# Optimization experiments

Hardware: AMD Instinct MI355X
Metric: run time of the kernel (lower is better)

## Reference

```python
import math
import jax
import jax.numpy as jnp
from jax import lax
import numpy as np

D_MODEL = 2048
BATCH = 1
SEQ = 16384
DEPTH = 4

MEM_LEN = 256
EPS = 1e-6
DN_HEADS = 8
DN_DK = 128
DN_DV = 128
DN_CONV = 4
DN_CHUNK = 64
SWA_HEADS = 8
SWA_KV_HEADS = 2
SWA_DH = 64
WINDOW = 128
SB_HEADS = 4
SB_DH = 128
SB_BLOCK = 128
X_HEADS = 4
X_DH = 128
D_FF = 4096
FFN_CONV = 3
N_BRANCH = 3

DN_QK_WIDTH = DN_HEADS * DN_DK
DN_WIDTH = DN_HEADS * DN_DV
SWA_WIDTH = SWA_HEADS * SWA_DH
SWA_KV_WIDTH = SWA_KV_HEADS * SWA_DH
SB_WIDTH = SB_HEADS * SB_DH
X_WIDTH = X_HEADS * X_DH
IN_SIZES = (2 * DN_QK_WIDTH + DN_WIDTH, DN_WIDTH, DN_HEADS, DN_HEADS, SWA_WIDTH, 2 * SWA_KV_WIDTH, 3 * SB_WIDTH, N_BRANCH * D_MODEL)
IN_COLS = sum(IN_SIZES)


def rmsnorm(x, g):
    xf = x.astype(jnp.float32)
    y = xf * lax.rsqrt(jnp.mean(xf * xf, axis=-1, keepdims=True) + EPS)
    return (y * g.astype(jnp.float32)).astype(x.dtype)


def l2norm(x):
    xf = x.astype(jnp.float32)
    return xf * lax.rsqrt(jnp.sum(xf * xf, axis=-1, keepdims=True) + EPS)


def causal_dwconv(x, w):
    width = w.shape[0]
    seq = x.shape[1]
    xp = jnp.pad(x, ((0, 0), (width - 1, 0), (0, 0)))
    out = xp[:, 0:seq] * w[0]
    for i in range(1, width):
        out = out + xp[:, i:i + seq] * w[i]
    return out


def split_cols(t, sizes):
    offsets = [int(o) for o in np.cumsum(sizes)[:-1]]
    return jnp.split(t, offsets, axis=-1)


def alibi_slopes(n):
    return jnp.exp2(-8.0 * (jnp.arange(n, dtype=jnp.float32) + 1.0) / n)


def gated_delta_rule(q, k, v, g, beta):
    bsz, seq, heads, dk = q.shape
    dv = v.shape[-1]
    c = DN_CHUNK
    n = seq // c
    f32 = jnp.float32

    def chunks(t):
        return t.astype(f32).reshape(bsz, n, c, heads, -1).transpose(0, 1, 3, 2, 4)

    qc = chunks(q) * (dk ** -0.5)
    kc = chunks(k)
    vc = chunks(v)
    gc = jnp.cumsum(g.astype(f32).reshape(bsz, n, c, heads).transpose(0, 1, 3, 2), axis=-1)
    bc = beta.astype(f32).reshape(bsz, n, c, heads).transpose(0, 1, 3, 2)[..., None]
    causal = jnp.tril(jnp.ones((c, c), dtype=bool))
    strict = jnp.tril(jnp.ones((c, c), dtype=bool), -1)
    diff = gc[..., :, None] - gc[..., None, :]
    decay = jnp.where(causal, jnp.exp(jnp.where(causal, diff, 0.0)), 0.0)
    kb = kc * bc
    kk = jnp.einsum('bnhid,bnhjd->bnhij', kb, kc) * decay
    t_mat = jnp.eye(c, dtype=f32) + jnp.where(strict, kk, 0.0)
    u = lax.linalg.triangular_solve(t_mat, vc * bc, left_side=True, lower=True, unit_diagonal=True)
    w = lax.linalg.triangular_solve(t_mat, kb * jnp.exp(gc)[..., None], left_side=True, lower=True, unit_diagonal=True)
    qk = jnp.einsum('bnhid,bnhjd->bnhij', qc, kc) * decay
    q_dec = qc * jnp.exp(gc)[..., None]
    k_dec = kc * jnp.exp(gc[..., -1:] - gc)[..., None]
    g_last = jnp.exp(gc[..., -1])

    def step(state, xs):
        qk_n, qd_n, kd_n, u_n, w_n, gl_n = xs
        v_new = u_n - jnp.einsum('bhcd,bhde->bhce', w_n, state)
        o = jnp.einsum('bhcd,bhde->bhce', qd_n, state) + jnp.einsum('bhij,bhje->bhie', qk_n, v_new)
        state = state * gl_n[..., None, None] + jnp.einsum('bhcd,bhce->bhde', kd_n, v_new)
        return state, o

    xs = tuple(jnp.moveaxis(t, 1, 0) for t in (qk, q_dec, k_dec, u, w, g_last))
    state0 = jnp.zeros((bsz, heads, dk, dv), f32)
    _, o = lax.scan(step, state0, xs)
    return o.transpose(1, 0, 3, 2, 4).reshape(bsz, seq, heads, dv)


def sliding_window_gqa(q, k, v, sinks):
    bsz, seq = q.shape[:2]
    n = seq // WINDOW
    grp = SWA_HEADS // SWA_KV_HEADS
    qb = q.reshape(bsz, n, WINDOW, SWA_KV_HEADS, grp, SWA_DH)

    def band(t):
        tb = t.reshape(bsz, n, WINDOW, SWA_KV_HEADS, SWA_DH)
        prev = jnp.pad(tb, ((0, 0), (1, 0), (0, 0), (0, 0), (0, 0)))[:, :-1]
        return jnp.concatenate([prev, tb], axis=2)

    kb = band(k)
    vb = band(v)
    s = jnp.einsum('bnqhgd,bnkhd->bnhgqk', qb, kb).astype(jnp.float32) * (SWA_DH ** -0.5)
    qi = jnp.arange(WINDOW)[:, None]
    kj = jnp.arange(2 * WINDOW)[None, :]
    dist = qi + WINDOW - kj
    blk = jnp.arange(n)[:, None, None]
    valid = (dist >= 0) & (dist < WINDOW) & (blk * WINDOW + kj - WINDOW >= 0)
    slopes = alibi_slopes(SWA_HEADS).reshape(SWA_KV_HEADS, grp)[:, :, None, None]
    s = s - slopes * dist.astype(jnp.float32)
    s = jnp.where(valid[None, :, None, None], s, -jnp.inf)
    sink = sinks.astype(jnp.float32).reshape(SWA_KV_HEADS, grp)[:, :, None, None]
    m = jnp.maximum(jnp.max(s, axis=-1, keepdims=True), sink)
    p = jnp.exp(s - m)
    p = p / (jnp.sum(p, axis=-1, keepdims=True) + jnp.exp(sink - m))
    o = jnp.einsum('bnhgqk,bnkhd->bnqhgd', p.astype(vb.dtype), vb)
    return o.reshape(bsz, seq, SWA_WIDTH)


def stick_breaking_attention(q, k, v):
    bsz, seq, heads, dh = q.shape
    n = seq // SB_BLOCK
    f32 = jnp.float32
    tri_incl = jnp.tril(jnp.ones((SB_BLOCK, SB_BLOCK), f32))
    tri_blocks = jnp.tril(jnp.ones((n, n), f32), -1)
    scale = dh ** -0.5
    outs = []
    for i in range(n):
        nk = i + 1
        length = nk * SB_BLOCK
        q_blk = q[:, i * SB_BLOCK:(i + 1) * SB_BLOCK]
        k_blk = k[:, :length]
        v_blk = v[:, :length]
        z = jnp.einsum('bqhd,bshd->bhqs', q_blk, k_blk).astype(f32) * scale
        qpos = i * SB_BLOCK + jnp.arange(SB_BLOCK)
        valid = jnp.arange(length)[None, :] < qpos[:, None]
        zm = jnp.where(valid, z, -jnp.inf)
        l = jax.nn.log_sigmoid(-zm).reshape(bsz, heads, SB_BLOCK, nk, SB_BLOCK)
        rev_in = jnp.einsum('bhqnj,js->bhqns', l, tri_incl)
        after = jnp.einsum('bhqm,mn->bhqn', jnp.sum(l, axis=-1), tri_blocks[:nk, :nk])
        rev = (rev_in + after[..., None]).reshape(bsz, heads, SB_BLOCK, length)
        a = jnp.exp(zm + rev)
        outs.append(jnp.einsum('bhqs,bshd->bqhd', a.astype(v.dtype), v_blk))
    o = jnp.concatenate(outs, axis=1)
    return o.reshape(bsz, seq, heads * dh)


def hybrid_mixer(xn, w_in, dn_conv, dn_a_log, dn_dt_bias, dn_norm, swa_sinks, w_br_dn, w_br_swa, w_br_sb, w_o):
    bsz, seq, _ = xn.shape
    proj = xn @ w_in
    dn_qkv, dn_z, dn_a, dn_b, swa_q, swa_kv, sb_qkv, gates = split_cols(proj, IN_SIZES)
    dn_qkv = jax.nn.silu(causal_dwconv(dn_qkv, dn_conv))
    q, k, v = split_cols(dn_qkv, (DN_QK_WIDTH, DN_QK_WIDTH, DN_WIDTH))
    q = l2norm(q.reshape(bsz, seq, DN_HEADS, DN_DK))
    k = l2norm(k.reshape(bsz, seq, DN_HEADS, DN_DK))
    v = v.reshape(bsz, seq, DN_HEADS, DN_DV)
    g = -jnp.exp(dn_a_log.astype(jnp.float32)) * jax.nn.softplus(dn_a.astype(jnp.float32) + dn_dt_bias.astype(jnp.float32))
    beta = jax.nn.sigmoid(dn_b.astype(jnp.float32))
    o_dn = gated_delta_rule(q, k, v, g, beta)
    o_dn = rmsnorm(o_dn, dn_norm) * jax.nn.silu(dn_z.reshape(bsz, seq, DN_HEADS, DN_DV).astype(jnp.float32))
    y_dn = o_dn.reshape(bsz, seq, DN_WIDTH).astype(xn.dtype)
    swa_k, swa_v = split_cols(swa_kv, (SWA_KV_WIDTH, SWA_KV_WIDTH))
    y_swa = sliding_window_gqa(swa_q.reshape(bsz, seq, SWA_HEADS, SWA_DH), swa_k.reshape(bsz, seq, SWA_KV_HEADS, SWA_DH), swa_v.reshape(bsz, seq, SWA_KV_HEADS, SWA_DH), swa_sinks)
    sb_q, sb_k, sb_v = split_cols(sb_qkv, (SB_WIDTH, SB_WIDTH, SB_WIDTH))
    y_sb = stick_breaking_attention(sb_q.reshape(bsz, seq, SB_HEADS, SB_DH), sb_k.reshape(bsz, seq, SB_HEADS, SB_DH), sb_v.reshape(bsz, seq, SB_HEADS, SB_DH))
    gate = jax.nn.sigmoid(gates).reshape(bsz, seq, N_BRANCH, D_MODEL)
    merged = gate[:, :, 0] * (y_dn @ w_br_dn) + gate[:, :, 1] * (y_swa @ w_br_swa) + gate[:, :, 2] * (y_sb @ w_br_sb)
    return merged @ w_o


def memory_cross_attention(hn, mem_n, w_xq, w_xkv, w_xo):
    bsz, seq, _ = hn.shape
    q = (hn @ w_xq).reshape(bsz, seq, X_HEADS, X_DH)
    kv = (mem_n @ w_xkv).reshape(bsz, mem_n.shape[1], 2, X_HEADS, X_DH)
    s = jnp.einsum('bqhd,bmhd->bhqm', q, kv[:, :, 0]).astype(jnp.float32) * (X_DH ** -0.5)
    p = jax.nn.softmax(s, axis=-1)
    o = jnp.einsum('bhqm,bmhd->bqhd', p.astype(kv.dtype), kv[:, :, 1])
    return o.reshape(bsz, seq, X_WIDTH) @ w_xo


def conv_ffn(hn, w_up, ffn_conv, w_down):
    up = causal_dwconv(hn @ w_up, ffn_conv)
    gate, val = jnp.split(up, 2, axis=-1)
    return (jax.nn.silu(gate) * val) @ w_down


def setup_inputs(seed: int = 0) -> dict:
    key = jax.random.key(seed)
    ks = jax.random.split(key, 24)
    f32 = jnp.float32

    def dense(k, shape, fan_in):
        return jax.random.normal(k, shape, f32) * (fan_in ** -0.5)

    def gain(k, shape):
        return 1.0 + 0.02 * jax.random.normal(k, shape, f32)

    dt = jnp.exp(jax.random.uniform(ks[6], (DEPTH, DN_HEADS), f32, minval=math.log(1e-3), maxval=math.log(0.1)))
    return {
        'x': jax.random.normal(ks[0], (BATCH, SEQ, D_MODEL), f32),
        'mem': jax.random.normal(ks[1], (BATCH, MEM_LEN, D_MODEL), f32),
        'norm_mix': gain(ks[2], (DEPTH, D_MODEL)),
        'w_in': dense(ks[3], (DEPTH, D_MODEL, IN_COLS), D_MODEL),
        'dn_conv': dense(ks[4], (DEPTH, DN_CONV, 2 * DN_QK_WIDTH + DN_WIDTH), DN_CONV),
        'dn_a_log': jnp.log(jax.random.uniform(ks[5], (DEPTH, DN_HEADS), f32, minval=1.0, maxval=16.0)),
        'dn_dt_bias': dt + jnp.log(-jnp.expm1(-dt)),
        'dn_norm': gain(ks[7], (DEPTH, DN_DV)),
        'swa_sinks': 0.5 * jax.random.normal(ks[8], (DEPTH, SWA_HEADS), f32),
        'w_br_dn': dense(ks[9], (DEPTH, DN_WIDTH, D_MODEL), DN_WIDTH),
        'w_br_swa': dense(ks[10], (DEPTH, SWA_WIDTH, D_MODEL), SWA_WIDTH),
        'w_br_sb': dense(ks[11], (DEPTH, SB_WIDTH, D_MODEL), SB_WIDTH),
        'w_o': dense(ks[12], (DEPTH, D_MODEL, D_MODEL), D_MODEL),
        'norm_xattn': gain(ks[13], (DEPTH, D_MODEL)),
        'norm_mem': gain(ks[14], (DEPTH, D_MODEL)),
        'w_xq': dense(ks[15], (DEPTH, D_MODEL, X_WIDTH), D_MODEL),
        'w_xkv': dense(ks[16], (DEPTH, D_MODEL, 2 * X_WIDTH), D_MODEL),
        'w_xo': dense(ks[17], (DEPTH, X_WIDTH, D_MODEL), X_WIDTH),
        'norm_ffn': gain(ks[18], (DEPTH, D_MODEL)),
        'w_up': dense(ks[19], (DEPTH, D_MODEL, 2 * D_FF), D_MODEL),
        'ffn_conv': dense(ks[20], (DEPTH, FFN_CONV, 2 * D_FF), FFN_CONV),
        'w_down': dense(ks[21], (DEPTH, D_FF, D_MODEL), D_FF),
        'norm_final': gain(ks[22], (D_MODEL,)),
# ... rest of the reference not shown
```

## Files before the change

kernel.hip:

```cpp
#include <hip/hip_runtime.h>
#include <cstdio>
#include <cstdint>

#define GAS __attribute__((address_space(1)))
#define LAS __attribute__((address_space(3)))
typedef unsigned short bf16;
typedef unsigned u32x4 __attribute__((ext_vector_type(4)));
typedef unsigned u32x2 __attribute__((ext_vector_type(2)));
typedef float f32x4 __attribute__((ext_vector_type(4)));
typedef float f32x2 __attribute__((ext_vector_type(2)));
typedef short bf16x8 __attribute__((ext_vector_type(8)));

constexpr int S_ = 16384, D_ = 2048, DEPTH_ = 4, MEML = 256, DFF = 4096;
constexpr int NPROJ = 12800;
constexpr int PC_DNQ = 0, PC_DNK = 1024, PC_DNV = 2048, PC_A = 3072, PC_B = 3080, PC_SBK = 3328, PC_GATE = 3840, PC_Z = 9984,
              PC_SWAQ = 11008, PC_SWAK = 11520, PC_SWAV = 11648, PC_SBQ = 11776, PC_SBV = 12288;
constexpr int NPART_A = 4096, NPART_B = NPROJ - NPART_A;
constexpr int IN_COLS_SRC = 12560;
constexpr float EPS_ = 1e-6f;

constexpr size_t MiB = 1u << 20;
constexpr size_t WS_CTL = 0, CTL_ZERO_BYTES = 1 * MiB;
constexpr size_t WS_WIN = 2 * MiB;
constexpr size_t WS_WUP = 202 * MiB;
// ... 65 lines not shown
__device__ __forceinline__ int launder_s(int x) { asm volatile("" : "+s"(x)); return x; }
namespace pg8 {
#define PG8_LAS __attribute__((address_space(3)))
typedef unsigned short bf16_t;
constexpr int BM = 256, BK = 64, HALF = 128, HTB = HALF * BK * 2, STAGE_BYTES = 8 * HTB, NXCD = 8, WGM = 8;
__host__ __device__ __forceinline__ int lds_byte(int r, int c) { const int st = (r >> 4) * 2 + (c >> 5), rr = r & 15, cc = c & 31, ob = rr * 64 + cc * 2; return st * 1024 + (ob ^ (((ob >> 9) & 1) << 5)); }
__host__ __device__ __forceinline__ void stage_rc(int b, int& R, int& C) { const int st = b / 1024, sb = b % 1024, swz = sb ^ (((sb >> 9) & 1) << 5); R = (st >> 1) * 16 + swz / 64; C = (st & 1) * 32 + (swz % 64) / 2; }
__host__ __device__ __forceinline__ int perm32(int rho) { const int n = rho >> 4, i = rho & 15; return 8 * (i >> 2) + 4 * n + (i & 3); }
struct Unit { int pm, pn; };
struct Gemm { const bf16_t* A; const bf16_t* Bt; int M, N, K, lda, ldb; };
struct StaticOrder {
    int nM, nN, nwg, G, c;
    __host__ __device__ void init(int M, int N, int G_, int c_) { nM = M / BM; nN = N / BM; nwg = nM * nN; G = G_; c = c_; }
    __host__ __device__ bool next(int i, Unit& u) const {
        const long L = (long)i * G + c; if (L >= nwg) return false;
        int wgid = (int)L; { const int q = nwg / NXCD, r = nwg % NXCD, xcd = wgid % NXCD, off = wgid / NXCD; wgid = (xcd < r ? xcd * (q + 1) : r * (q + 1) + (xcd - r) * q) + off; }
        const int nig = WGM * nN, gid = wgid / nig, fm = gid * WGM, gsz = (nM - fm) < WGM ? (nM - fm) : WGM;
        u.pm = fm + ((wgid % nig) % gsz); u.pn = (wgid % nig) / gsz; return true;
    }
    __device__ __forceinline__ void a_ready(const Unit&) const {}
    __device__ __forceinline__ void done(const Unit&) const {}
};
struct EpiBf16 {
    static constexpr bool PERM = true, AFTER_DRAIN = false;
    bf16_t* O; int ldc; const unsigned long long* ssq;
    __device__ __forceinline__ void operator()(const f32x4 (&acc)[2][2][4][2], const Unit& u, int wr, int wc, int fr, int fq) const {
        const int row0 = u.pm * BM + wr * 64 + fr, col0 = u.pn * BM + wc * 64 + 8 * fq;
        float rs[2][4];
        if (ssq) { unsigned long long q[2][4];
#pragma unroll
            for (int ai = 0; ai < 2; ++ai)
#pragma unroll
                for (int m = 0; m < 4; ++m) q[ai][m] = ssq[row0 + ai * HALF + m * 16];
#pragma unroll
            for (int ai = 0; ai < 2; ++ai)
#pragma unroll
                for (int m = 0; m < 4; ++m) rs[ai][m] = rsqrtf((float)q[ai][m] * (1.f / (2048.f * 1048576.f)) + 1e-6f);
        } else {
#pragma unroll
            for (int ai = 0; ai < 2; ++ai)
#pragma unroll
                for (int m = 0; m < 4; ++m) rs[ai][m] = 1.f; }
#pragma unroll
        for (int ai = 0; ai < 2; ++ai)
#pragma unroll
            for (int m = 0; m < 4; ++m) { const int row = row0 + ai * HALF + m * 16; bf16_t* rowp = O + (size_t)row * ldc + col0;
#pragma unroll
                for (int bj = 0; bj < 2; ++bj) { const f32x4 v0 = acc[ai][bj][m][0] * rs[ai][m], v1 = acc[ai][bj][m][1] * rs[ai][m];
                    u32x4 w; w.x = cvt_pk_bf16(v0[0], v0[1]); w.y = cvt_pk_bf16(v0[2], v0[3]); w.z = cvt_pk_bf16(v1[0], v1[1]); w.w = cvt_pk_bf16(v1[2], v1[3]);
                    *(u32x4*)(rowp + bj * 32) = w; } }
    }
};
struct EpiProj {
    static constexpr bool PERM = true, AFTER_DRAIN = false;
    bf16_t* O; int ldc; const unsigned long long* ssq; unsigned char* gq; int glo, ghi;
    __device__ __forceinline__ void operator()(const f32x4 (&acc)[2][2][4][2], const Unit& u, int wr, int wc, int fr, int fq) const {
        const int row0 = u.pm * BM + wr * 64 + fr, col0 = u.pn * BM + wc * 64 + 8 * fq;
        float rs[2][4];
        { unsigned long long q[2][4];
#pragma unroll
            for (int ai = 0; ai < 2; ++ai)
#pragma unroll
                for (int m = 0; m < 4; ++m) q[ai][m] = ssq[row0 + ai * HALF + m * 16];
#pragma unroll
            for (int ai = 0; ai < 2; ++ai)
#pragma unroll
                for (int m = 0; m < 4; ++m) rs[ai][m] = rsqrtf((float)q[ai][m] * (1.f / (2048.f * 1048576.f)) + 1e-6f); }
        const bool isg = (u.pn * BM >= glo) && (u.pn * BM < ghi);
        if (!isg) {
#pragma unroll
            for (int ai = 0; ai < 2; ++ai)
#pragma unroll
                for (int m = 0; m < 4; ++m) { const int row = row0 + ai * HALF + m * 16; bf16_t* rowp = O + (size_t)row * ldc + col0;
#pragma unroll
                    for (int bj = 0; bj < 2; ++bj) { const f32x4 v0 = acc[ai][bj][m][0] * rs[ai][m], v1 = acc[ai][bj][m][1] * rs[ai][m];
                        u32x4 w; w.x = cvt_pk_bf16(v0[0], v0[1]); w.y = cvt_pk_bf16(v0[2], v0[3]); w.z = cvt_pk_bf16(v1[0], v1[1]); w.w = cvt_pk_bf16(v1[2], v1[3]);
                        *(u32x4*)(rowp + bj * 32) = w; } }
        } else {
#define SGQ(x) ((unsigned)(__builtin_amdgcn_rcpf(1.f + __expf(-(x))) * 255.f + 0.5f))
#pragma unroll
            for (int ai = 0; ai < 2; ++ai)
#pragma unroll
                for (int m = 0; m < 4; ++m) { const int row = row0 + ai * HALF + m * 16; unsigned char* rowp = gq + (size_t)row * 6144 + (col0 - glo);
#pragma unroll
                    for (int bj = 0; bj < 2; ++bj) { const f32x4 v0 = acc[ai][bj][m][0] * rs[ai][m], v1 = acc[ai][bj][m][1] * rs[ai][m];
                        u32x2 w; w.x = SGQ(v0[0]) | (SGQ(v0[1]) << 8) | (SGQ(v0[2]) << 16) | (SGQ(v0[3]) << 24); w.y = SGQ(v1[0]) | (SGQ(v1[1]) << 8) | (SGQ(v1[2]) << 16) | (SGQ(v1[3]) << 24);
                        *(u32x2*)(rowp + bj * 32) = w; } }
#undef SGQ
        }
    }
};
struct EpiRes {
    static constexpr bool PERM = true, AFTER_DRAIN = false;
    bf16_t* hb; int ldc; unsigned long long* ssq;
    __device__ __forceinline__ void operator()(const f32x4 (&acc)[2][2][4][2], const Unit& u, int wr, int wc, int fr, int fq) const {
        const int row0 = u.pm * BM + wr * 64 + fr, col0 = u.pn * BM + wc * 64 + 8 * fq;
        u32x4 bs[2][4][2];
#pragma unroll
        for (int ai = 0; ai < 2; ++ai)
#pragma unroll
            for (int m = 0; m < 4; ++m)
#pragma unroll
                for (int bj = 0; bj < 2; ++bj) bs[ai][m][bj] = *(const u32x4*)(hb + (size_t)(row0 + ai * HALF + m * 16) * ldc + col0 + bj * 32);
#pragma unroll
        for (int ai = 0; ai < 2; ++ai)
#pragma unroll
            for (int m = 0; m < 4; ++m) { const int row = row0 + ai * HALF + m * 16; const size_t off = (size_t)row * ldc + col0; float ss = 0.f;
#pragma unroll
                for (int bj = 0; bj < 2; ++bj) { const u32x4 b = bs[ai][m][bj]; const f32x4 a0 = acc[ai][bj][m][0], a1 = acc[ai][bj][m][1];
                    const float v0 = bf_lo(b.x) + a0[0], v1 = bf_hi(b.x) + a0[1], v2 = bf_lo(b.y) + a0[2], v3 = bf_hi(b.y) + a0[3];
                    const float v4 = bf_lo(b.z) + a1[0], v5 = bf_hi(b.z) + a1[1], v6 = bf_lo(b.w) + a1[2], v7 = bf_hi(b.w) + a1[3];
                    ss += (v0 * v0 + v1 * v1) + (v2 * v2 + v3 * v3) + (v4 * v4 + v5 * v5) + (v6 * v6 + v7 * v7);
                    u32x4 w; w.x = cvt_pk_bf16(v0, v1); w.y = cvt_pk_bf16(v2, v3); w.z = cvt_pk_bf16(v4, v5); w.w = cvt_pk_bf16(v6, v7);
                    *(u32x4*)(hb + off + bj * 32) = w; }
                ss += __shfl_xor(ss, 16); ss += __shfl_xor(ss, 32);
                if (fq == 0) atomicAdd(ssq + row, (unsigned long long)(ss * 1048576.f)); }
    }
};
template <int MODE> struct EpiGate {
    static constexpr bool PERM = true, AFTER_DRAIN = false;
    const unsigned char* gate; int ldg; bf16_t* mrgb; int ldc;
    __device__ __forceinline__ void operator()(const f32x4 (&acc)[2][2][4][2], const Unit& u, int wr, int wc, int fr, int fq) const {
        const int row0 = u.pm * BM + wr * 64 + fr, col0 = u.pn * BM + wc * 64 + 8 * fq;
#pragma unroll
        for (int ai = 0; ai < 2; ++ai) {
            u32x2 gw[4][2]; u32x4 pv[4][2];
#pragma unroll
            for (int m = 0; m < 4; ++m)
#pragma unroll
                for (int bj = 0; bj < 2; ++bj) { const int row = row0 + ai * HALF + m * 16;
                    gw[m][bj] = *(const u32x2*)(gate + (size_t)row * ldg + col0 + bj * 32);
                    if (MODE != 0) pv[m][bj] = *(const u32x4*)(mrgb + (size_t)row * ldc + col0 + bj * 32); }
#pragma unroll
            for (int m = 0; m < 4; ++m)
#pragma unroll
                for (int bj = 0; bj < 2; ++bj) { const size_t off = (size_t)(row0 + ai * HALF + m * 16) * ldc + col0 + bj * 32;
                    const u32x2 g2 = gw[m][bj]; const f32x4 a0 = acc[ai][bj][m][0], a1 = acc[ai][bj][m][1];
                    const float k255 = 1.f / 255.f;
                    float v[8];
                    v[0] = (float)(g2.x & 255u) * k255 * a0[0]; v[1] = (float)((g2.x >> 8) & 255u) * k255 * a0[1]; v[2] = (float)((g2.x >> 16) & 255u) * k255 * a0[2]; v[3] = (float)(g2.x >> 24) * k255 * a0[3];
                    v[4] = (float)(g2.y & 255u) * k255 * a1[0]; v[5] = (float)((g2.y >> 8) & 255u) * k255 * a1[1]; v[6] = (float)((g2.y >> 16) & 255u) * k255 * a1[2]; v[7] = (float)(g2.y >> 24) * k255 * a1[3];
                    if (MODE != 0) { const u32x4 p = pv[m][bj]; v[0] += bf_lo(p.x); v[1] += bf_hi(p.x); v[2] += bf_lo(p.y); v[3] += bf_hi(p.y); v[4] += bf_lo(p.z); v[5] += bf_hi(p.z); v[6] += bf_lo(p.w); v[7] += bf_hi(p.w); }
                    u32x4 w; w.x = cvt_pk_bf16(v[0], v[1]); w.y = cvt_pk_bf16(v[2], v[3]); w.z = cvt_pk_bf16(v[4], v[5]); w.w = cvt_pk_bf16(v[6], v[7]);
                    *(u32x4*)(mrgb + off) = w; }
        }
    }
};

template <class Epi, class Sched, bool ALIGN_EPI = true>
__device__ __forceinline__ void gemm_phase(PG8_LAS unsigned char* lds, const Gemm g, const Sched& S, const Epi& E) {
    const int tid = launder_v(threadIdx.x), wid = __builtin_amdgcn_readfirstlane(tid >> 6), lane = tid & 63, wr = wid >> 2, wc = wid & 3, fr = lane & 15, fq = lane >> 4;
    const int K = g.K, nt = K / BK;
    unsigned voffA[2], voffB[2];
#pragma unroll
    for (int i = 0; i < 2; ++i) { int R, C; stage_rc(tid * 16 + i * 8192, R, C); const int Rb = 64 * (R >> 5) + perm32(R & 31);
        voffA[i] = (unsigned)(R * g.lda + C) * 2u; voffB[i] = (unsigned)(Rb * g.ldb + C) * 2u; }
    const size_t kstep = (size_t)(BK * 2);
    const size_t hstepA = (size_t)HALF * g.lda * 2, hstepB = (size_t)32 * g.ldb * 2;
    const size_t tstepA = 2 * hstepA, tstepB = (size_t)BM * g.ldb * 2;
    const unsigned ldsw = (unsigned)wid * 1024u;
    const int aoff = lds_byte(wr * 64 + fr, fq * 8), boff = lds_byte(wc * 32 + fr, fq * 8);
#define PG8_SA(b, h) (((b) * 2 + (h)) * HTB)
#define PG8_SB(b, h) ((4 + (b) * 2 + (h)) * HTB)
#define PG8_STAGE(bufoff, gbase, voff) do { _Pragma("unroll") for (int _i = 0; _i < 2; ++_i) \
        __builtin_amdgcn_global_load_lds((const unsigned*)((const char*)(gbase) + (voff)[_i]), (PG8_LAS unsigned*)(lds + (bufoff) + ldsw + _i * 8192), 16, 0, 0); } while (0)
// ... 21 lines not shown
    S.a_ready(cur);
    PG8_STAGE(PG8_SB(0, 0), cB, voffB); PG8_STAGE(PG8_SB(0, 1), cB + hstepB, voffB); PG8_STAGE(PG8_SA(0, 0), cA, voffA); PG8_STAGE(PG8_SA(0, 1), cA + hstepA, voffA);
    if (wr == 1) PG8_BAR;
    PG8_WAIT_V(2); PG8_BAR;
    PG8_STAGE(PG8_SB(1, 0), cB + kstep, voffB); PG8_STAGE(PG8_SA(1, 0), cA + kstep, voffA); PG8_STAGE(PG8_SB(1, 1), cB + hstepB + kstep, voffB);
    PG8_WAIT_V(6); PG8_BAR;
    for (;;) {
        const bool has_next = S.next(ui + 1, nxt);
        const char* nA = has_next ? (const char*)g.A + (size_t)nxt.pm * tstepA : cA; const char* nB = has_next ? (const char*)g.Bt + (size_t)nxt.pn * tstepB : cB;
        for (int t = 0; t < nt; t += 2) {
            const bool last = (t == nt - 2);
            const char* a1 = cA + (size_t)(t + 1) * kstep;
            const char* a2 = last ? nA : cA + (size_t)(t + 2) * kstep; const char* b2 = last ? nB : cB + (size_t)(t + 2) * kstep;
            const char* a3 = a2 + kstep; const char* b3 = b2 + kstep;
            if (last && has_next) S.a_ready(nxt);
            PG8_LDB(B0, 0, 0); PG8_LDB(B1, 0, 1); PG8_SCHED; PG8_LDA(At, 0, 0); PG8_STAGE(PG8_SA(1, 1), a1 + hstepA, voffA);
            PG8_WAIT_V(8); PG8_WAIT_L(0); PG8_BAR; PG8_MMA(0, 0, At, B0); PG8_MMA(0, 1, At, B1); PG8_BAR; PG8_SCHED;
            PG8_LDA(At, 0, 1); PG8_STAGE(PG8_SB(0, 0), b2, voffB); PG8_STAGE(PG8_SB(0, 1), b2 + hstepB, voffB); PG8_STAGE(PG8_SA(0, 0), a2, voffA);
            PG8_WAIT_V(8); PG8_WAIT_L(0); PG8_BAR; PG8_MMA(1, 0, At, B0); PG8_MMA(1, 1, At, B1); PG8_BAR; PG8_SCHED;
            PG8_LDB(B0, 1, 0); PG8_LDB(B1, 1, 1); PG8_SCHED; PG8_LDA(At, 1, 0); PG8_STAGE(PG8_SA(0, 1), a2 + hstepA, voffA);
            PG8_WAIT_V(8); PG8_WAIT_L(0); PG8_BAR; PG8_MMA(0, 0, At, B0); PG8_MMA(0, 1, At, B1); PG8_BAR; PG8_SCHED;
            PG8_LDA(At, 1, 1); PG8_STAGE(PG8_SB(1, 0), b3, voffB); PG8_STAGE(PG8_SB(1, 1), b3 + hstepB, voffB); PG8_STAGE(PG8_SA(1, 0), a3, voffA);
            PG8_WAIT_V(8); PG8_WAIT_L(0); PG8_BAR; PG8_MMA(1, 0, At, B0); PG8_MMA(1, 1, At, B1); PG8_BAR; PG8_SCHED;
        }
        if constexpr (ALIGN_EPI) { if (wr == 0) PG8_BAR; }
        E(acc, cur, wr, wc, fr, fq);
        if (!has_next) break;
#pragma unroll
        for (int a = 0; a < 2; ++a)
#pragma unroll
            for (int b = 0; b < 2; ++b)
#pragma unroll
                for (int m = 0; m < 4; ++m)
#pragma unroll
                    for (int n = 0; n < 2; ++n) acc[a][b][m][n] = (f32x4){0.f, 0.f, 0.f, 0.f};
        cur = nxt; cA = nA; cB = nB; ++ui;
        if constexpr (ALIGN_EPI) { if (wr == 1) PG8_BAR; }
    }
    PG8_WAIT_V(0);
    if constexpr (!ALIGN_EPI) { if (wr == 0) PG8_BAR; }
    PG8_BAR;
#undef PG8_SA
#undef PG8_SB
#undef PG8_STAGE
#undef PG8_LDA
#undef PG8_LDB
// ... 46 lines not shown
        if (nloc == 0u) { xcd_barrier_complete(bar, b.x, b.G, nloc, nx); b.st[0] = nloc; b.st[1] = nx; }
        const unsigned old = xb_add(&bar[XB_XSUB(b.x)], 1u);
        const unsigned gen = old / nloc;
        if (old + 1u == (gen + 1u) * nloc) {
            __builtin_amdgcn_fence(__ATOMIC_RELEASE, "agent");
            asm volatile("s_waitcnt vmcnt(0)" ::: "memory");
            const unsigned og = xb_add(&bar[XB_TOP], 1u);
            const unsigned tg = og / nx;
            if (og + 1u == (tg + 1u) * nx) xb_add(&bar[XB_TOPGEN], 1u);
            else XB_SPIN(xb_ld(&bar[XB_TOPGEN]) == tg, bar);
            __builtin_amdgcn_fence(__ATOMIC_ACQUIRE, "agent");
            xb_add(&bar[XB_XGEN(b.x)], 1u);
            asm volatile("s_waitcnt vmcnt(0)" ::: "memory");
        } else {
            XB_SPIN(xb_ld(&bar[XB_XGEN(b.x)]) == gen, bar);
            __builtin_amdgcn_fence(__ATOMIC_ACQUIRE, "agent");
            asm volatile("s_waitcnt vmcnt(0)" ::: "memory");
        }
    }
    __syncthreads();
}

template <int MODE>
__device__ __forceinline__ void transpose_item(const float* __restrict__ W, int K, int Nsrc, bf16* __restrict__ WT, LAS float* scr, int kb, int nb, int lane, const float* __restrict__ gk) {
    const int k0 = 64 * kb, n0 = 32 * nb;
    const int dstc = n0 + (lane & 31);
    int srcc = dstc;
    if (MODE == 1) srcc = dstc < 3072 ? dstc : (dstc < 3088 ? dstc - 3072 + 4096 : (dstc < 3328 ? -1 : (dstc < 3840 ? dstc - 3328 + 5392 : (dstc < 9984 ? dstc - 3840 + 6416 : (dstc < 11008 ? dstc - 9984 + 3072 :
                          (dstc < 11520 ? dstc - 11008 + 4112 : (dstc < 11776 ? dstc - 11520 + 4624 : (dstc < 12288 ? dstc - 11776 + 4880 : dstc - 12288 + 5904))))))));
    const bool ok = srcc >= 0; const int sc = ok ? srcc : 0;
    const float* wp = W + (size_t)(k0 + (lane >> 5)) * Nsrc + sc;
    float v[32];
#pragma unroll
    for (int i = 0; i < 32; ++i) v[i] = wp[(size_t)(2 * i) * Nsrc];
    if (gk) { float gv[32];
#pragma unroll
        for (int i = 0; i < 32; ++i) gv[i] = gk[k0 + 2 * i + (lane >> 5)];
#pragma unroll
        for (int i = 0; i < 32; ++i) v[i] *= gv[i]; }
#pragma unroll
    for (int i = 0; i < 32; ++i) scr[(2 * i + (lane >> 5)) * 33 + (lane & 31)] = ok ? v[i] : 0.f;
    LDS_WAIT(); asm volatile("" ::: "memory");
    const int c = lane & 7;
#pragma unroll
    for (int j = 0; j < 4; ++j) { const int n = (lane >> 3) + 8 * j; const LAS float* s = scr + (8 * c) * 33 + n;
        u32x4 o; o.x = cvt_pk_bf16(s[0 * 33], s[1 * 33]); o.y = cvt_pk_bf16(s[2 * 33], s[3 * 33]); o.z = cvt_pk_bf16(s[4 * 33], s[5 * 33]); o.w = cvt_pk_bf16(s[6 * 33], s[7 * 33]);
        *(u32x4*)(WT + (size_t)(n0 + n) * K + k0 + 8 * c) = o; }
    LDS_WAIT(); asm volatile("" ::: "memory");
}
__device__ __forceinline__ void rms_row_bf16(const float* xrow, const float* g, bf16* orow, int lane) {
    const f32x4* xr = (const f32x4*)xrow + lane; f32x4 v[8]; float s = 0.f;
#pragma unroll
    for (int j = 0; j < 8; ++j) { v[j] = xr[64 * j]; s += (v[j].x * v[j].x + v[j].y * v[j].y) + (v[j].z * v[j].z + v[j].w * v[j].w); }
    const float rstd = rsqrtf(wave_sum(s) * (1.f / D_) + EPS_);
    const f32x4* gr = (const f32x4*)g + lane;
    u32x2* o8 = (u32x2*)orow + lane;
    f32x4 gq[8];
#pragma unroll
    for (int j = 0; j < 8; ++j) gq[j] = gr[64 * j];
#pragma unroll
    for (int j = 0; j < 8; ++j) { const f32x4 gv = gq[j]; u32x2 w; w.x = cvt_pk_bf16(v[j].x * rstd * gv.x, v[j].y * rstd * gv.y); w.y = cvt_pk_bf16(v[j].z * rstd * gv.z, v[j].w * rstd * gv.w); o8[64 * j] = w; }
}
__device__ __forceinline__ void rms_row_f32_inplace(float* xrow, const float* g, int lane) {
    f32x4* xr = (f32x4*)xrow + lane; f32x4 v[8]; float s = 0.f;
#pragma unroll
    for (int j = 0; j < 8; ++j) { v[j] = xr[64 * j]; s += (v[j].x * v[j].x + v[j].y * v[j].y) + (v[j].z * v[j].z + v[j].w * v[j].w); }
    const float rstd = rsqrtf(wave_sum(s) * (1.f / D_) + EPS_);
    const f32x4* gr = (const f32x4*)g + lane;
#pragma unroll
    for (int j = 0; j < 8; ++j) { const f32x4 gv = gr[64 * j]; xr[64 * j] = v[j] * rstd * gv; }
// ... 679 lines not shown
#define PHASE_IDS() const int tid = launder_v(threadIdx.x), lane = tid & 63, wave = __builtin_amdgcn_readfirstlane(tid >> 6), gw = bx * NWAVES + wave; (void)lane; (void)gw; (void)tid; WS_PTRS()

#define WS_PTRS() unsigned char* ws = (unsigned char*)arg_ptr(24); float* hbuf = (float*)arg_ptr(23); (void)hbuf; \
    bf16* Win_t = (bf16*)(ws + WS_WIN); bf16* Wup_t = (bf16*)(ws + WS_WUP); bf16* Wdn_t = (bf16*)(ws + WS_WDN); bf16* Wo_t = (bf16*)(ws + WS_WO); \
    bf16* Wbd_t = (bf16*)(ws + WS_WBD); bf16* Wbs_t = (bf16*)(ws + WS_WBS); bf16* Wbb_t = (bf16*)(ws + WS_WBB); \
    bf16* Wxq_t = (bf16*)(ws + WS_WXQ); bf16* Wxkv_t = (bf16*)(ws + WS_WXKV); bf16* Wxo_t = (bf16*)(ws + WS_WXO); \
    bf16* XN = (bf16*)(ws + WS_XN); bf16* PROJ = (bf16*)(ws + WS_PROJ); bf16* UP = (bf16*)(ws + WS_UP); bf16* ACT = (bf16*)(ws + WS_ACT); \
    unsigned char* DPREP = ws + WS_DPREP; bf16* ORAW = (bf16*)(ws + WS_ORAW); bf16* OPB = (bf16*)(ws + WS_OPB); (void)OPB; bf16* Y = (bf16*)(ws + WS_Y); \
    unsigned char* GATES = ws + WS_MRG; (void)GATES; bf16* MRGB = (bf16*)(ws + WS_MRGB); bf16* XQ = (bf16*)(ws + WS_XQ); bf16* XO = (bf16*)(ws + WS_XO); \
    bf16* KV = (bf16*)(ws + WS_KV); bf16* MEMN = (bf16*)(ws + WS_MEMN); float* GL = (float*)(ws + WS_GL); unsigned* ctl = (unsigned*)(ws + WS_CTL); unsigned long long* SSQ = (unsigned long long*)(ws + WS_SSQ); (void)SSQ; \
    (void)Win_t; (void)Wup_t; (void)Wdn_t; (void)Wo_t; (void)Wbd_t; (void)Wbs_t; (void)Wbb_t; (void)Wxq_t; (void)Wxkv_t; (void)Wxo_t; (void)XN; (void)PROJ; (void)UP; (void)ACT; \
    (void)DPREP; (void)ORAW; (void)Y; (void)MRGB; (void)XQ; (void)XO; (void)KV; (void)MEMN; (void)GL; (void)ctl

#define CONVERT_WEIGHTS(LIN, LREST, W0_, NW_) do { \
        LAS float* scr = (LAS float*)(lds + wave * 16384); \
        constexpr int N_IN = 32 * 400, N_UP = 32 * 256, N_DN = 64 * 64, N_O = 32 * 64, N_BD = 16 * 64, N_BS = 8 * 64, N_XQ = 32 * 16, N_XKV = 32 * 32, N_XO = 8 * 64; \
        constexpr int N_REST = N_UP + N_DN + N_O + N_BD + 2 * N_BS + N_XQ + N_XKV + N_XO; \
        const int lin_ = (LIN), lrest_ = (LREST); \
        const int nitems_ = (lin_ >= 0 ? N_IN : 0) + (lrest_ >= 0 ? N_REST : 0); \
        _Pragma("unroll 1") for (int it = (W0_); it < nitems_; it += (NW_)) { \
            int r = it; \
            if (lin_ >= 0) { if (r < N_IN) { const int kb = r / 400, nb = r % 400; \
                transpose_item<1>(AIN(3) + (size_t)lin_ * 2048 * IN_COLS_SRC, 2048, IN_COLS_SRC, Win_t + (size_t)lin_ * NPROJ * 2048, scr, kb, nb, lane, AIN(2) + lin_ * 2048); continue; } r -= N_IN; } \
            TR_CASE(N_UP, 19, 2048, 8192, Wup_t, AIN(18) + lrest_ * 2048) TR_CASE(N_DN, 21, 4096, 2048, Wdn_t, nullptr) TR_CASE(N_O, 12, 2048, 2048, Wo_t, nullptr) TR_CASE(N_BD, 9, 1024, 2048, Wbd_t, nullptr) \
            TR_CASE(N_BS, 10, 512, 2048, Wbs_t, nullptr) TR_CASE(N_BS, 11, 512, 2048, Wbb_t, nullptr) TR_CASE(N_XQ, 15, 2048, 512, Wxq_t, AIN(13) + lrest_ * 2048) TR_CASE(N_XKV, 16, 2048, 1024, Wxkv_t, nullptr) TR_CASE(N_XO, 17, 512, 2048, Wxo_t, nullptr) \
        } } while (0)
#define TR_CASE(NPER, IDX, KK, NN, DSTP, GK) \
            if (r < (NPER)) { const int kb = r / ((NN) / 32), nb = r % ((NN) / 32); \
                transpose_item<0>(AIN(IDX) + (size_t)lrest_ * (KK) * (NN), KK, NN, (DSTP) + (size_t)lrest_ * (NN) * (KK), scr, kb, nb, lane, GK); continue; } r -= (NPER);
    {
        PHASE_IDS();
        CONVERT_WEIGHTS(0, -1, gw, NGW);
#pragma unroll 1
        for (int m = gw; m < S_; m += NGW) {
            const f32x4* xr = (const f32x4*)(AIN(0) + (size_t)m * D_) + lane; u32x2* o8 = (u32x2*)(XN + (size_t)m * D_) + lane; float ss = 0.f;
            f32x4 xv[8];
#pragma unroll
            for (int j = 0; j < 8; ++j) xv[j] = xr[64 * j];
#pragma unroll
            for (int j = 0; j < 8; ++j) { const f32x4 v = xv[j]; ss += (v.x * v.x + v.y * v.y) + (v.z * v.z + v.w * v.w); u32x2 w; w.x = cvt_pk_bf16(v.x, v.y); w.y = cvt_pk_bf16(v.z, v.w); o8[64 * j] = w; }
            ss = wave_sum(ss); if (lane == 0) SSQ[m] = (unsigned long long)(ss * 1048576.f); }
#pragma unroll 1
        for (int it = gw; it < 4 * MEML; it += NGW) { const int l = it / MEML, m = it % MEML;
            rms_row_bf16(AIN(1) + (size_t)m * D_, AIN(14) + l * D_, MEMN + ((size_t)l * MEML + m) * D_, lane); }
    }
    GRID_BAR();

#pragma unroll 1
    for (int l = 0; l < DEPTH_; ++l) {
// ... 48 lines not shown
              int u0, u1, u2;
              if (NSH == 248) {
                  const bool shortg = (j >= 184 && j < 192) || j >= 200;
                  if (shortg) { const int si = j < 192 ? j - 184 : 8 + (j - 200); u0 = 2 * si; u1 = 2 * si + 1; u2 = 256 + si; }
                  else { const int li = j < 184 ? j : j - 8;
                      if (li < 144) { u0 = 112 + li; u1 = 256 + 56 + li; u2 = -1; }
                      else { const int k2 = li - 144; u0 = 256 + 200 + k2; u1 = k2 < 8 ? 256 + 248 + k2 : -1; u2 = -1; } } }
              else { u0 = j; u1 = j + NSH; u2 = j + 2 * NSH; if (u1 >= 512) u1 = -1; if (u2 >= 512) u2 = -1; }
#pragma unroll 1
              for (int k = 0; k < 3; ++k) { const int u = (k == 0) ? u0 : (k == 1 ? u1 : u2);
                  if (u < 0) continue;
                  if (u < 256) sb_unit(lds, PROJ, __uint_as_float(ctl[CW_KMAX + l * 64 + (u & 3)]), Y, u & 3, u >> 2, tid);
                  else swa_unit(lds, PROJ, sinks, Y, (u - 256) & 1, (u - 256) >> 1, tid); }
            }
            __syncthreads();
            if (!late) { CONVERT_WEIGHTS(-1, l, gw - 8 * NWAVES, NGW - 8 * NWAVES); }
        } }
        GRID_BAR();
        { PHASE_IDS();
#pragma unroll 1
          for (int t = gw; t < S_; t += 2 * NGW) { dpost_token(ORAW, OPB, PROJ, AIN(7) + l * 128, Y, t, lane); dpost_token(ORAW, OPB, PROJ, AIN(7) + l * 128, Y, t + NGW, lane); } }
        GRID_BAR();
        { WS_PTRS(); pg8::StaticOrder SO; SO.init(S_, D_, G, bx);
          { pg8::Gemm g{Y, Wbd_t + (size_t)l * 2048 * 1024, S_, D_, 1024, 2048, 1024}; pg8::EpiGate<0> E{GATES, 6144, MRGB, D_};
            pg8::gemm_phase<pg8::EpiGate<0>, pg8::StaticOrder, true>(lds, g, SO, E); }
          { pg8::Gemm g{Y + 1024, Wbs_t + (size_t)l * 2048 * 512, S_, D_, 512, 2048, 512}; pg8::EpiGate<1> E{GATES + 2048, 6144, MRGB, D_};
            pg8::gemm_phase<pg8::EpiGate<1>, pg8::StaticOrder, true>(lds, g, SO, E); }
          { pg8::Gemm g{Y + 1536, Wbb_t + (size_t)l * 2048 * 512, S_, D_, 512, 2048, 512}; pg8::EpiGate<2> E{GATES + 4096, 6144, MRGB, D_};
            pg8::gemm_phase<pg8::EpiGate<2>, pg8::StaticOrder, true>(lds, g, SO, E); } }
        GRID_BAR();
        { WS_PTRS(); pg8::Gemm g{MRGB, Wo_t + (size_t)l * D_ * D_, S_, D_, D_, D_, D_}; pg8::StaticOrder SO; SO.init(S_, D_, G, bx);
          pg8::EpiRes E{XN, D_, SSQ + (size_t)(3 * l + 1) * S_};
          pg8::gemm_phase<pg8::EpiRes, pg8::StaticOrder, true>(lds, g, SO, E); }
        GRID_BAR();
        { WS_PTRS(); pg8::Gemm g{XN, Wxq_t + (size_t)l * 512 * D_, S_, 512, D_, D_, D_}; pg8::StaticOrder SO; SO.init(S_, 512, G, bx);
          pg8::EpiBf16 E{XQ, 512, SSQ + (size_t)(3 * l + 1) * S_};
          pg8::gemm_phase<pg8::EpiBf16, pg8::StaticOrder, true>(lds, g, SO, E); }
        { WS_PTRS(); pg8::Gemm g{MEMN + (size_t)l * MEML * D_, Wxkv_t + (size_t)l * 1024 * D_, MEML, 1024, D_, D_, D_}; pg8::StaticOrder SO; SO.init(MEML, 1024, G, (bx + G - 128) % G);
          pg8::EpiBf16 E{KV + (size_t)l * MEML * 1024, 1024, nullptr};
          pg8::gemm_phase<pg8::EpiBf16, pg8::StaticOrder, true>(lds, g, SO, E); }
        { PHASE_IDS(); if (bx >= 132 && l + 1 < DEPTH_) { CONVERT_WEIGHTS(l + 1, -1, gw - 132 * NWAVES, NGW - 132 * NWAVES); } }
        GRID_BAR();
        { PHASE_IDS();
#pragma unroll 1
          for (int u = bx; u < 256; u += G) xattn_unit(lds, XQ, KV + (size_t)l * MEML * 1024, XO, u & 3, u >> 2, tid);
          __syncthreads(); }
        GRID_BAR();
        { WS_PTRS(); pg8::Gemm g{XO, Wxo_t + (size_t)l * D_ * 512, S_, D_, 512, 512, 512}; pg8::StaticOrder SO; SO.init(S_, D_, G, bx);
          pg8::EpiRes E{XN, D_, SSQ + (size_t)(3 * l + 2) * S_};
          pg8::gemm_phase<pg8::EpiRes, pg8::StaticOrder, true>(lds, g, SO, E); }
        GRID_BAR();
        { WS_PTRS(); pg8::Gemm g{XN, Wup_t + (size_t)l * 8192 * D_, S_, 8192, D_, D_, D_}; pg8::StaticOrder SO; SO.init(S_, 8192, G, bx);
// ... 45 lines not shown
```

Measured before the change: 9.464 ms.

## Fuse three branch-gate GEMMs into one K=2048 GEMM with mid-loop gate rescaling

Packs the three branch output projection weights into one concatenated 2048x2048 transposed matrix. The three separate GEMMs, each of which read and rewrote the merged buffer, become a single GEMM. Gate weighting is applied by rescaling the accumulator at the K-tile boundaries using ratios of the quantized gates, so only one final store to the merge buffer is needed. The quantized gate is clamped to at least 1 so the division is never by zero, which slightly changes numerics and adds per-element reciprocals mid-loop.

```diff
diff --git a/kernel.hip b/kernel.hip
--- a/kernel.hip
+++ b/kernel.hip
@@ -111,7 +111,7 @@
     __device__ __forceinline__ void done(const Unit&) const {}
 };
 struct EpiBf16 {
-    static constexpr bool PERM = true, AFTER_DRAIN = false;
+    static constexpr bool PERM = true, AFTER_DRAIN = false, HAS_MID = false;
     bf16_t* O; int ldc; const unsigned long long* ssq;
     __device__ __forceinline__ void operator()(const f32x4 (&acc)[2][2][4][2], const Unit& u, int wr, int wc, int fr, int fq) const {
         const int row0 = u.pm * BM + wr * 64 + fr, col0 = u.pn * BM + wc * 64 + 8 * fq;
@@ -141,7 +141,7 @@
     }
 };
 struct EpiProj {
-    static constexpr bool PERM = true, AFTER_DRAIN = false;
+    static constexpr bool PERM = true, AFTER_DRAIN = false, HAS_MID = false;
     bf16_t* O; int ldc; const unsigned long long* ssq; unsigned char* gq; int glo, ghi;
     __device__ __forceinline__ void operator()(const f32x4 (&acc)[2][2][4][2], const Unit& u, int wr, int wc, int fr, int fq) const {
         const int row0 = u.pm * BM + wr * 64 + fr, col0 = u.pn * BM + wc * 64 + 8 * fq;
@@ -166,7 +166,7 @@
                         u32x4 w; w.x = cvt_pk_bf16(v0[0], v0[1]); w.y = cvt_pk_bf16(v0[2], v0[3]); w.z = cvt_pk_bf16(v1[0], v1[1]); w.w = cvt_pk_bf16(v1[2], v1[3]);
                         *(u32x4*)(rowp + bj * 32) = w; } }
         } else {
-#define SGQ(x) ((unsigned)(__builtin_amdgcn_rcpf(1.f + __expf(-(x))) * 255.f + 0.5f))
+#define SGQ(x) (max((unsigned)(__builtin_amdgcn_rcpf(1.f + __expf(-(x))) * 255.f + 0.5f), 1u))
 #pragma unroll
             for (int ai = 0; ai < 2; ++ai)
 #pragma unroll
@@ -180,7 +180,7 @@
     }
 };
 struct EpiRes {
-    static constexpr bool PERM = true, AFTER_DRAIN = false;
+    static constexpr bool PERM = true, AFTER_DRAIN = false, HAS_MID = false;
     bf16_t* hb; int ldc; unsigned long long* ssq;
     __device__ __forceinline__ void operator()(const f32x4 (&acc)[2][2][4][2], const Unit& u, int wr, int wc, int fr, int fq) const {
         const int row0 = u.pm * BM + wr * 64 + fr, col0 = u.pn * BM + wc * 64 + 8 * fq;
@@ -207,7 +207,7 @@
     }
 };
 template <int MODE> struct EpiGate {
-    static constexpr bool PERM = true, AFTER_DRAIN = false;
+    static constexpr bool PERM = true, AFTER_DRAIN = false, HAS_MID = false;
     const unsigned char* gate; int ldg; bf16_t* mrgb; int ldc;
     __device__ __forceinline__ void operator()(const f32x4 (&acc)[2][2][4][2], const Unit& u, int wr, int wc, int fr, int fq) const {
         const int row0 = u.pm * BM + wr * 64 + fr, col0 = u.pn * BM + wc * 64 + 8 * fq;
@@ -230,6 +230,58 @@
                     v[0] = (float)(g2.x & 255u) * k255 * a0[0]; v[1] = (float)((g2.x >> 8) & 255u) * k255 * a0[1]; v[2] = (float)((g2.x >> 16) & 255u) * k255 * a0[2]; v[3] = (float)(g2.x >> 24) * k255 * a0[3];
                     v[4] = (float)(g2.y & 255u) * k255 * a1[0]; v[5] = (float)((g2.y >> 8) & 255u) * k255 * a1[1]; v[6] = (float)((g2.y >> 16) & 255u) * k255 * a1[2]; v[7] = (float)(g2.y >> 24) * k255 * a1[3];
                     if (MODE != 0) { const u32x4 p = pv[m][bj]; v[0] += bf_lo(p.x); v[1] += bf_hi(p.x); v[2] += bf_lo(p.y); v[3] += bf_hi(p.y); v[4] += bf_lo(p.z); v[5] += bf_hi(p.z); v[6] += bf_lo(p.w); v[7] += bf_hi(p.w); }
+                    u32x4 w; w.x = cvt_pk_bf16(v[0], v[1]); w.y = cvt_pk_bf16(v[2], v[3]); w.z = cvt_pk_bf16(v[4], v[5]); w.w = cvt_pk_bf16(v[6], v[7]);
+                    *(u32x4*)(mrgb + off) = w; }
+        }
+    }
+};
+
+struct EpiMerge {
+    static constexpr bool PERM = true, AFTER_DRAIN = false, HAS_MID = true;
+    const unsigned char* gate; int ldg; bf16_t* mrgb; int ldc;
+    __device__ __forceinline__ bool is_mid(int ktiles_done) const { return ktiles_done == 16 || ktiles_done == 24; }
+    __device__ __forceinline__ void mid(f32x4 (&acc)[2][2][4][2], const Unit& u, int wr, int wc, int fr, int fq, int ktiles_done) const {
+        const int row0 = launder_v(u.pm * BM + wr * 64 + fr), col0 = launder_v(u.pn * BM + wc * 64 + 8 * fq);
+        const unsigned char* gnum = gate + (ktiles_done == 16 ? 0 : 2048); const unsigned char* gden = gnum + 2048;
+#pragma unroll
+        for (int ai = 0; ai < 2; ++ai)
+#pragma unroll
+          for (int mh = 0; mh < 2; ++mh) {
+            u32x2 gn[2][2], gd[2][2];
+#pragma unroll
+            for (int m2 = 0; m2 < 2; ++m2)
+#pragma unroll
+                for (int bj = 0; bj < 2; ++bj) { const size_t off = (size_t)(row0 + ai * HALF + (2 * mh + m2) * 16) * ldg + col0 + bj * 32; gn[m2][bj] = *(const u32x2*)(gnum + off); gd[m2][bj] = *(const u32x2*)(gden + off); }
+#pragma unroll
+            for (int m2 = 0; m2 < 2; ++m2)
+#pragma unroll
+                for (int bj = 0; bj < 2; ++bj) { const u32x2 a = gn[m2][bj], b = gd[m2][bj]; const int m = 2 * mh + m2;
+#define MRG_R(w_, sh_) ((float)(((a.w_) >> (sh_)) & 255u) * __builtin_amdgcn_rcpf((float)(((b.w_) >> (sh_)) & 255u)))
+                    acc[ai][bj][m][0][0] *= MRG_R(x, 0); acc[ai][bj][m][0][1] *= MRG_R(x, 8); acc[ai][bj][m][0][2] *= MRG_R(x, 16); acc[ai][bj][m][0][3] *= MRG_R(x, 24);
+                    acc[ai][bj][m][1][0] *= MRG_R(y, 0); acc[ai][bj][m][1][1] *= MRG_R(y, 8); acc[ai][bj][m][1][2] *= MRG_R(y, 16); acc[ai][bj][m][1][3] *= MRG_R(y, 24);
+#undef MRG_R
+                }
+          }
+    }
+    __device__ __forceinline__ void operator()(const f32x4 (&acc)[2][2][4][2], const Unit& u, int wr, int wc, int fr, int fq) const {
+        const int row0 = launder_v(u.pm * BM + wr * 64 + fr), col0 = launder_v(u.pn * BM + wc * 64 + 8 * fq);
+        const unsigned char* g3 = gate + 4096;
+#pragma unroll
+        for (int ai = 0; ai < 2; ++ai) {
+            u32x2 gw[4][2];
+#pragma unroll
+            for (int m = 0; m < 4; ++m)
+#pragma unroll
+                for (int bj = 0; bj < 2; ++bj) gw[m][bj] = *(const u32x2*)(g3 + (size_t)(row0 + ai * HALF + m * 16) * ldg + col0 + bj * 32);
+#pragma unroll
+            for (int m = 0; m < 4; ++m)
+#pragma unroll
+                for (int bj = 0; bj < 2; ++bj) { const size_t off = (size_t)(row0 + ai * HALF + m * 16) * ldc + col0 + bj * 32;
+                    const u32x2 g2 = gw[m][bj]; const f32x4 a0 = acc[ai][bj][m][0], a1 = acc[ai][bj][m][1];
+                    const float k255 = 1.f / 255.f;
+                    float v[8];
+                    v[0] = (float)(g2.x & 255u) * k255 * a0[0]; v[1] = (float)((g2.x >> 8) & 255u) * k255 * a0[1]; v[2] = (float)((g2.x >> 16) & 255u) * k255 * a0[2]; v[3] = (float)(g2.x >> 24) * k255 * a0[3];
+                    v[4] = (float)(g2.y & 255u) * k255 * a1[0]; v[5] = (float)((g2.y >> 8) & 255u) * k255 * a1[1]; v[6] = (float)((g2.y >> 16) & 255u) * k255 * a1[2]; v[7] = (float)(g2.y >> 24) * k255 * a1[3];
                     u32x4 w; w.x = cvt_pk_bf16(v[0], v[1]); w.y = cvt_pk_bf16(v[2], v[3]); w.z = cvt_pk_bf16(v[4], v[5]); w.w = cvt_pk_bf16(v[6], v[7]);
                     *(u32x4*)(mrgb + off) = w; }
         }
@@ -297,6 +349,7 @@
             PG8_WAIT_V(8); PG8_WAIT_L(0); PG8_BAR; PG8_MMA(0, 0, At, B0); PG8_MMA(0, 1, At, B1); PG8_BAR; PG8_SCHED;
             PG8_LDA(At, 1, 1); PG8_STAGE(PG8_SB(1, 0), b3, voffB); PG8_STAGE(PG8_SB(1, 1), b3 + hstepB, voffB); PG8_STAGE(PG8_SA(1, 0), a3, voffA);
             PG8_WAIT_V(8); PG8_WAIT_L(0); PG8_BAR; PG8_MMA(1, 0, At, B0); PG8_MMA(1, 1, At, B1); PG8_BAR; PG8_SCHED;
+            if constexpr (Epi::HAS_MID) { if (E.is_mid(t + 2)) { E.mid(acc, cur, wr, wc, fr, fq, t + 2); PG8_SCHED; } }
         }
         if constexpr (ALIGN_EPI) { if (wr == 0) PG8_BAR; }
         E(acc, cur, wr, wc, fr, fq);
@@ -389,7 +442,7 @@
 }
 
 template <int MODE>
-__device__ __forceinline__ void transpose_item(const float* __restrict__ W, int K, int Nsrc, bf16* __restrict__ WT, LAS float* scr, int kb, int nb, int lane, const float* __restrict__ gk) {
+__device__ __forceinline__ void transpose_item(const float* __restrict__ W, int K, int Nsrc, bf16* __restrict__ WT, LAS float* scr, int kb, int nb, int lane, const float* __restrict__ gk, int ldw = 0  ) {
     const int k0 = 64 * kb, n0 = 32 * nb;
     const int dstc = n0 + (lane & 31);
     int srcc = dstc;
@@ -412,7 +465,7 @@
 #pragma unroll
     for (int j = 0; j < 4; ++j) { const int n = (lane >> 3) + 8 * j; const LAS float* s = scr + (8 * c) * 33 + n;
         u32x4 o; o.x = cvt_pk_bf16(s[0 * 33], s[1 * 33]); o.y = cvt_pk_bf16(s[2 * 33], s[3 * 33]); o.z = cvt_pk_bf16(s[4 * 33], s[5 * 33]); o.w = cvt_pk_bf16(s[6 * 33], s[7 * 33]);
-        *(u32x4*)(WT + (size_t)(n0 + n) * K + k0 + 8 * c) = o; }
+        *(u32x4*)(WT + (size_t)(n0 + n) * (ldw ? ldw : K) + k0 + 8 * c) = o; }
     LDS_WAIT(); asm volatile("" ::: "memory");
 }
 __device__ __forceinline__ void rms_row_bf16(const float* xrow, const float* g, bf16* orow, int lane) {
@@ -1138,9 +1191,12 @@
             int r = it; \
             if (lin_ >= 0) { if (r < N_IN) { const int kb = r / 400, nb = r % 400; \
                 transpose_item<1>(AIN(3) + (size_t)lin_ * 2048 * IN_COLS_SRC, 2048, IN_COLS_SRC, Win_t + (size_t)lin_ * NPROJ * 2048, scr, kb, nb, lane, AIN(2) + lin_ * 2048); continue; } r -= N_IN; } \
-            TR_CASE(N_UP, 19, 2048, 8192, Wup_t, AIN(18) + lrest_ * 2048) TR_CASE(N_DN, 21, 4096, 2048, Wdn_t, nullptr) TR_CASE(N_O, 12, 2048, 2048, Wo_t, nullptr) TR_CASE(N_BD, 9, 1024, 2048, Wbd_t, nullptr) \
-            TR_CASE(N_BS, 10, 512, 2048, Wbs_t, nullptr) TR_CASE(N_BS, 11, 512, 2048, Wbb_t, nullptr) TR_CASE(N_XQ, 15, 2048, 512, Wxq_t, AIN(13) + lrest_ * 2048) TR_CASE(N_XKV, 16, 2048, 1024, Wxkv_t, nullptr) TR_CASE(N_XO, 17, 512, 2048, Wxo_t, nullptr) \
+            TR_CASE(N_UP, 19, 2048, 8192, Wup_t, AIN(18) + lrest_ * 2048) TR_CASE(N_DN, 21, 4096, 2048, Wdn_t, nullptr) TR_CASE(N_O, 12, 2048, 2048, Wo_t, nullptr) TR_CASEW(N_BD, 9, 1024, 2048, 0) \
+            TR_CASEW(N_BS, 10, 512, 2048, 1024) TR_CASEW(N_BS, 11, 512, 2048, 1536) TR_CASE(N_XQ, 15, 2048, 512, Wxq_t, AIN(13) + lrest_ * 2048) TR_CASE(N_XKV, 16, 2048, 1024, Wxkv_t, nullptr) TR_CASE(N_XO, 17, 512, 2048, Wxo_t, nullptr) \
         } } while (0)
+#define TR_CASEW(NPER, IDX, KK, NN, KOFF) \
+            if (r < (NPER)) { const int kb = r / ((NN) / 32), nb = r % ((NN) / 32); \
+                transpose_item<0>(AIN(IDX) + (size_t)lrest_ * (KK) * (NN), KK, NN, Wbd_t + (size_t)lrest_ * 2048 * 2048 + (KOFF), scr, kb, nb, lane, nullptr, 2048); continue; } r -= (NPER);
 #define TR_CASE(NPER, IDX, KK, NN, DSTP, GK) \
             if (r < (NPER)) { const int kb = r / ((NN) / 32), nb = r % ((NN) / 32); \
                 transpose_item<0>(AIN(IDX) + (size_t)lrest_ * (KK) * (NN), KK, NN, (DSTP) + (size_t)lrest_ * (NN) * (KK), scr, kb, nb, lane, GK); continue; } r -= (NPER);
@@ -1235,12 +1291,8 @@
           for (int t = gw; t < S_; t += 2 * NGW) { dpost_token(ORAW, OPB, PROJ, AIN(7) + l * 128, Y, t, lane); dpost_token(ORAW, OPB, PROJ, AIN(7) + l * 128, Y, t + NGW, lane); } }
         GRID_BAR();
         { WS_PTRS(); pg8::StaticOrder SO; SO.init(S_, D_, G, bx);
-          { pg8::Gemm g{Y, Wbd_t + (size_t)l * 2048 * 1024, S_, D_, 1024, 2048, 1024}; pg8::EpiGate<0> E{GATES, 6144, MRGB, D_};
-            pg8::gemm_phase<pg8::EpiGate<0>, pg8::StaticOrder, true>(lds, g, SO, E); }
-          { pg8::Gemm g{Y + 1024, Wbs_t + (size_t)l * 2048 * 512, S_, D_, 512, 2048, 512}; pg8::EpiGate<1> E{GATES + 2048, 6144, MRGB, D_};
-            pg8::gemm_phase<pg8::EpiGate<1>, pg8::StaticOrder, true>(lds, g, SO, E); }
-          { pg8::Gemm g{Y + 1536, Wbb_t + (size_t)l * 2048 * 512, S_, D_, 512, 2048, 512}; pg8::EpiGate<2> E{GATES + 4096, 6144, MRGB, D_};
-            pg8::gemm_phase<pg8::EpiGate<2>, pg8::StaticOrder, true>(lds, g, SO, E); } }
+          pg8::Gemm g{Y, Wbd_t + (size_t)l * 2048 * 2048, S_, D_, 2048, 2048, 2048}; pg8::EpiMerge E{GATES, 6144, MRGB, D_};
+          pg8::gemm_phase<pg8::EpiMerge, pg8::StaticOrder, true>(lds, g, SO, E); }
         GRID_BAR();
         { WS_PTRS(); pg8::Gemm g{MRGB, Wo_t + (size_t)l * D_ * D_, S_, D_, D_, D_, D_}; pg8::StaticOrder SO; SO.init(S_, D_, G, bx);
           pg8::EpiRes E{XN, D_, SSQ + (size_t)(3 * l + 1) * S_};
```

New measurement: 9.397 ms. About the same (-0.7%).
